# Kernel tuning notes

Hardware: AMD Instinct MI355X
Metric: run time of the kernel (lower is better)

Reference implementation:

```python
import math
import jax, jax.numpy as jnp
from jax import lax
import numpy as np

D_MODEL = 1024
BATCH = 16
SEQ = 256
DEPTH = 4
DEC_BATCH = 2
DEC_SEQ = 1024
PAST_LEN = 512

GRID_W = 64
D_MIX = D_MODEL
H_A = 4
DA = 64
H_B = 4
DB = 64
NA_ROWS = 8
NA_COLS = 16
NA_QCB = 16
NA_KCB = NA_QCB + NA_COLS
H_C = 4
DC = 64
CHUNK = 64
D_FF = 4 * D_MODEL
QBLK = 128
ROPE_BASE = 10000.0
EPS = 1e-5
ALPHA = (2 * DEPTH) ** 0.25
BETA = (8 * DEPTH) ** -0.25
A_QK = H_A * 2 * DA
A_V = H_A * 2 * DA
B_W = H_B * DB
C_W = H_C * DC
C_GATES = 4 * H_C
IN_SIZES = (A_QK, A_QK, A_V, B_W, B_W, B_W, C_W, C_W, C_W, C_W, C_GATES)
N_IN = A_QK * 2 + A_V + 3 * B_W + 4 * C_W + C_GATES


def layer_norm(x, g, b):
    xf = x.astype(jnp.float32)
    mu = jnp.mean(xf, -1, keepdims=True)
    var = jnp.mean(jnp.square(xf - mu), -1, keepdims=True)
    return ((xf - mu) * lax.rsqrt(var + EPS) * g.astype(jnp.float32) + b.astype(jnp.float32)).astype(x.dtype)


def head_rms(x, g):
    xf = x.astype(jnp.float32)
    return xf * lax.rsqrt(jnp.mean(xf * xf, -1, keepdims=True) + EPS) * g.astype(jnp.float32)


def merge_heads(x):
    b, h, n, d = x.shape
    return x.transpose(0, 2, 1, 3).reshape(b, n, h * d)


def split_proj(p, gate_bias):
    b, n, _ = p.shape
    offs = np.cumsum(IN_SIZES)[:-1].tolist()
    aq, ak, av, bq, bk, bv, cq, ck, cv, co, cg = jnp.split(p, offs, axis=-1)
    two = lambda t: t.reshape(b, n, H_A, 2, DA).transpose(0, 2, 1, 3, 4)
    heads = lambda t, h: t.reshape(b, n, h, -1).transpose(0, 2, 1, 3)
    gates = (cg + gate_bias).astype(jnp.float32).reshape(b, n, 4, H_C).transpose(0, 2, 3, 1)
    return (two(aq), two(ak), heads(av, H_A), heads(bq, H_B), heads(bk, H_B), heads(bv, H_B),
            heads(cq, H_C), heads(ck, H_C), heads(cv, H_C), heads(co, H_C), gates)


def map_query_blocks(fn, q):
    b, h, nq = q.shape[:3]
    nb = nq // QBLK
    qb = jnp.moveaxis(q.reshape(b, h, nb, QBLK, *q.shape[3:]), 2, 0)
    out = lax.map(fn, qb)
    return jnp.moveaxis(out, 0, 2).reshape(b, h, nq, -1)


def rope_1d(x, cos, sin):
    half = x.shape[-1] // 2
    x1, x2 = x[..., :half], x[..., half:]
    return jnp.concatenate([x1 * cos - x2 * sin, x1 * sin + x2 * cos], axis=-1)


def axial_rope(x):
    n = x.shape[2]
    dh = DA // 2
    nf = dh // 2
    freqs = ROPE_BASE ** (-jnp.arange(nf, dtype=jnp.float32) / nf)
    t = jnp.arange(n)
    row = (t // GRID_W).astype(jnp.float32)
    col = (t % GRID_W).astype(jnp.float32)
    ar = (row[:, None] * freqs).reshape(n, 1, nf)
    ac = (col[:, None] * freqs).reshape(n, 1, nf)
    xf = x.astype(jnp.float32)
    out = jnp.concatenate([rope_1d(xf[..., :dh], jnp.cos(ar), jnp.sin(ar)),
                           rope_1d(xf[..., dh:], jnp.cos(ac), jnp.sin(ac))], axis=-1)
    return out.astype(x.dtype)


def diff_lambda_value(lp, lam_init):
    lp = lp.astype(jnp.float32)
    return jnp.exp(jnp.sum(lp[0] * lp[1])) - jnp.exp(jnp.sum(lp[2] * lp[3])) + lam_init


def diff_attention(q, k, v, lam, g, lam_init):
    scale = DA ** -0.5

    def block(qb):
        s = jnp.einsum('bhqmd,bhkmd->bhmqk', qb, k).astype(jnp.float32) * scale
        p = jax.nn.softmax(s, axis=-1)
        a = p[:, :, 0] - lam * p[:, :, 1]
        return jnp.einsum('bhqk,bhkv->bhqv', a.astype(v.dtype), v)

    o = map_query_blocks(block, q)
    return (head_rms(o, g) * (1.0 - lam_init)).astype(v.dtype)


def dense_attention(q, k, v):
    scale = q.shape[-1] ** -0.5

    def block(qb):
        s = jnp.einsum('bhqd,bhkd->bhqk', qb, k).astype(jnp.float32) * scale
        p = jax.nn.softmax(s, axis=-1)
        return jnp.einsum('bhqk,bhkd->bhqd', p.astype(v.dtype), v)

    return map_query_blocks(block, q)


def neighbourhood_attention(q, k, v, ctx_k, ctx_v, rpb):
    b, h, n, d = q.shape
    rows = n // GRID_W
    kh = min(NA_ROWS, rows)
    ncb = GRID_W // NA_QCB
    r = jnp.arange(rows)
    key_rows = jnp.clip(r - kh // 2, 0, rows - kh)[:, None] + jnp.arange(kh)[None, :]
    qcol = jnp.arange(GRID_W).reshape(ncb, NA_QCB)
    win_start = jnp.clip(qcol - NA_COLS // 2, 0, GRID_W - NA_COLS)
    blk_start = jnp.clip(jnp.arange(ncb) * NA_QCB - NA_COLS // 2, 0, GRID_W - NA_KCB)
    key_cols = blk_start[:, None] + jnp.arange(NA_KCB)[None, :]
    kc = key_cols[:, None, :]
    valid = (kc >= win_start[..., None]) & (kc < win_start[..., None] + NA_COLS)
    dr = key_rows - r[:, None] + NA_ROWS - 1
    dc = kc - qcol[..., None] + NA_COLS - 1
    bias = jnp.take(jnp.take(rpb, dr, axis=1, mode='clip'), dc, axis=3, mode='clip').astype(jnp.float32)
    bias = jnp.where(valid, bias, -jnp.inf).transpose(0, 1, 3, 4, 2, 5)
    qg = q.reshape(b, h, rows, ncb, NA_QCB, d)
    gather = lambda t: jnp.take(jnp.take(t.reshape(b, h, rows, GRID_W, d), key_rows, axis=2), key_cols, axis=4)
    kg = gather(k)
    vg = gather(v)
    scale = d ** -0.5
    s_loc = jnp.einsum('bhrjcd,bhrijkd->bhrjcik', qg, kg).astype(jnp.float32) * scale + bias[None]
    nloc = kh * NA_KCB
    s_loc = s_loc.reshape(b, h, rows, ncb, NA_QCB, nloc)
    s_ctx = jnp.einsum('bhrjcd,bhld->bhrjcl', qg, ctx_k).astype(jnp.float32) * scale
    p = jax.nn.softmax(jnp.concatenate([s_loc, s_ctx], axis=-1), axis=-1).astype(v.dtype)
    p_loc = p[..., :nloc].reshape(b, h, rows, ncb, NA_QCB, kh, NA_KCB)
    o = (jnp.einsum('bhrjcik,bhrijkd->bhrjcd', p_loc, vg)
         + jnp.einsum('bhrjcl,bhld->bhrjcd', p[..., nloc:], ctx_v))
    return o.reshape(b, h, n, d)


def mlstm_chunked(q, k, v, ig, lf, c0, n0, m0):
    b, h, n, _ = q.shape
    nc = n // CHUNK
    chunks = lambda t: jnp.moveaxis(t.reshape(b, h, nc, CHUNK, *t.shape[3:]), 2, 0)
    tri = jnp.tril(jnp.ones((CHUNK, CHUNK), bool))

    def step(carry, xs):
        cm, nm, m = carry
        qc, kc, vc, ic, fc = xs
        bcum = jnp.cumsum(fc, axis=-1)
        dmat = jnp.where(tri, bcum[..., :, None] - bcum[..., None, :] + ic[..., None, :], -jnp.inf)
        inter = bcum + m[..., None]
        m_t = jnp.maximum(inter, jnp.max(dmat, -1))
        s = jnp.einsum('bhtd,bhsd->bhts', qc, kc) * jnp.exp(dmat - m_t[..., None])
        e = jnp.exp(inter - m_t)
        num = e[..., None] * jnp.einsum('bhtd,bhdv->bhtv', qc, cm) + jnp.einsum('bhts,bhsv->bhtv', s, vc)
        den = e * jnp.einsum('bhtd,bhd->bht', qc, nm) + jnp.sum(s, -1)
        hout = num / jnp.maximum(jnp.abs(den), jnp.exp(-m_t))[..., None]
        b_tot = bcum[..., -1]
        g = b_tot[..., None] - bcum + ic
        m_new = jnp.maximum(b_tot + m, jnp.max(g, -1))
        decay = jnp.exp(b_tot + m - m_new)
        wk = jnp.exp(g - m_new[..., None])
        c_new = decay[..., None, None] * cm + jnp.einsum('bhs,bhsd,bhsv->bhdv', wk, kc, vc)
        n_new = decay[..., None] * nm + jnp.einsum('bhs,bhsd->bhd', wk, kc)
        return (c_new, n_new, m_new), hout

    (cf, nf, mf), hs = lax.scan(step, (c0, n0, m0), tuple(chunks(t) for t in (q, k, v, ig, lf)))
    return jnp.moveaxis(hs, 0, 2).reshape(b, h, n, -1), cf, nf, mf


def mlstm_mix(q, k, v, o, gates, g, c0, n0, m0):
    f32 = jnp.float32
    qf = q.astype(f32) * DC ** -0.5
    kf, vf = k.astype(f32), v.astype(f32)
    c0, n0, m0 = c0.astype(f32), n0.astype(f32), m0.astype(f32)
    i_fw, f_fw, i_bw, f_bw = gates[:, 0], gates[:, 1], gates[:, 2], gates[:, 3]
    h_f, cf, nf, mf = mlstm_chunked(qf, kf, vf, i_fw, jax.nn.log_sigmoid(f_fw), c0[:, 0], n0[:, 0], m0[:, 0])
    flip = lambda t: jnp.flip(t, axis=2)
    h_b, cb, nb, mb = mlstm_chunked(flip(qf), flip(kf), flip(vf), flip(i_bw), flip(jax.nn.log_sigmoid(f_bw)),
                                    c0[:, 1], n0[:, 1], m0[:, 1])
    hsum = h_f + flip(h_b)
    out = head_rms(hsum, g[:, None, :]) * jax.nn.sigmoid(o.astype(f32))
    return (out.astype(q.dtype), jnp.stack([cf, cb], 1), jnp.stack([nf, nb], 1), jnp.stack([mf, mb], 1))


def adaln(cond, w, b):
    return jnp.split(jax.nn.silu(cond) @ w + b, 6, axis=-1)


def channel_mix(x, shift, scale, gate, w1, w2, g, b):
    hmod = x * (1 + scale) + shift
    y = jnp.square(jax.nn.relu(hmod @ w1)) @ w2
    return layer_norm(ALPHA * x + gate * y, g, b)


def context_mix(h, wi, gb, lam, lam_init, dg, mg):
    b, l, _ = h.shape
    aq, ak, av, bq, bk, bv, cq, ck, cv, co, gates = split_proj(h @ wi, gb)
    oa = diff_attention(aq, ak, av, lam, dg, lam_init)
    ob = dense_attention(bq, bk, bv)
    zc = jnp.zeros((b, 2, H_C, DC, DC), jnp.float32)
    zn = jnp.zeros((b, 2, H_C, DC), jnp.float32)
    zm = jnp.zeros((b, 2, H_C), jnp.float32)
    oc, sc, sn, sm = mlstm_mix(cq, ck, cv, co, gates, mg, zc, zn, zm)
    mix = jnp.concatenate([merge_heads(oa), merge_heads(ob), merge_heads(oc)], -1).astype(h.dtype)
    return mix, ak.reshape(b, H_A, l, 2 * DA), av, bk, bv, sc, sn, sm


def latent_mix(h, wi, gb, lam, lam_init, dg, mg, rpb, ca_k, ca_v, cb_k, cb_v, s_c, s_n, s_m):
    b = h.shape[0]
    aq, ak, av, bq, bk, bv, cq, ck, cv, co, gates = split_proj(h @ wi, gb)
    lc = ca_k.shape[2]
    ka = jnp.concatenate([ca_k.reshape(b, H_A, lc, 2, DA).astype(ak.dtype), axial_rope(ak)], axis=2)
    va = jnp.concatenate([ca_v.astype(av.dtype), av], axis=2)
    oa = diff_attention(axial_rope(aq), ka, va, lam, dg, lam_init)
    ob = neighbourhood_attention(bq, bk, bv, cb_k.astype(bk.dtype), cb_v.astype(bv.dtype), rpb)
    oc, _, _, _ = mlstm_mix(cq, ck, cv, co, gates, mg, s_c, s_n, s_m)
    return jnp.concatenate([merge_heads(oa), merge_heads(ob), merge_heads(oc)], -1).astype(h.dtype)


def setup_inputs(seed: int = 0) -> dict:
# ... rest of the reference not shown
```

## Files before the change

### kernel.hip

```cpp
#include <hip/hip_runtime.h>
#include <hip/hip_cooperative_groups.h>
#include <cstdio>
namespace cg = cooperative_groups;

#ifndef IM
#define IM 0xffff
#endif
#ifndef IM
#define IM 0xffff
#endif
#ifndef DUPM
#define DUPM 0
#endif
#ifndef PHM
#define PHM 0xffff
#endif
#ifndef SINGLE_LAUNCH
#define SINGLE_LAUNCH 1
#endif

#define LAS __attribute__((address_space(3)))
typedef unsigned short bf16_t;
typedef __attribute__((ext_vector_type(8))) short bf16x8;
typedef __attribute__((ext_vector_type(4))) short bf16x4;
typedef __attribute__((ext_vector_type(4))) float f32x4;
#define DI __device__ __forceinline__

constexpr int NTOK = 6144, NCTX = 4096, DM = 1024, NIN = 3344, NINP = 3456, DFF = 4096;
constexpr float ALPHA = 1.681792830507429f;
constexpr float LOG2E = 1.4426950408889634f;
constexpr float LN_EPS = 1e-5f;

constexpr size_t al256(size_t x) { return (x + 255) & ~(size_t)255; }
constexpr size_t OFF_WT_IN = 0;
constexpr size_t OFF_WT_OUT = OFF_WT_IN + al256((size_t)4 * NINP * DM * 2);
constexpr size_t OFF_WT_1 = OFF_WT_OUT + al256((size_t)4 * DM * DM * 2);
constexpr size_t OFF_WT_2 = OFF_WT_1 + al256((size_t)4 * DFF * DM * 2);
constexpr size_t OFF_MOD = OFF_WT_2 + al256((size_t)4 * DFF * DM * 2);
constexpr size_t OFF_X = OFF_MOD + al256((size_t)4 * 3 * 6144 * 4);
constexpr size_t OFF_H = OFF_X + al256((size_t)NTOK * DM * 4);
constexpr size_t OFF_P = OFF_H + al256((size_t)NTOK * DM * 2);
constexpr size_t OFF_PT_AV = OFF_P + al256((size_t)NTOK * NIN * 2);
constexpr size_t OFF_PT_BV = OFF_PT_AV + al256((size_t)NTOK * 512 * 2);
constexpr size_t OFF_PT_CV = OFF_PT_BV + al256((size_t)NTOK * 256 * 2);
constexpr size_t OFF_PT_CK = OFF_PT_CV + al256((size_t)NTOK * 256 * 2);
constexpr size_t OFF_G = OFF_PT_CK + al256((size_t)NTOK * 256 * 2);
constexpr size_t OFF_MIX = OFF_G + al256((size_t)NTOK * 16 * 4);
constexpr size_t OFF_Y = OFF_MIX + al256((size_t)NTOK * DM * 2);
constexpr size_t OFF_U = OFF_Y + al256((size_t)NTOK * DM * 4);
constexpr size_t OFF_CAK = OFF_U + al256((size_t)NTOK * DFF * 2);
constexpr size_t OFF_CAVT = OFF_CAK + al256((size_t)32 * 512 * 128 * 2);
constexpr size_t OFF_CBK = OFF_CAVT + al256((size_t)32 * 512 * 128 * 2);
constexpr size_t OFF_CBVT = OFF_CBK + al256((size_t)32 * 512 * 64 * 2);
constexpr size_t OFF_C0T = OFF_CBVT + al256((size_t)32 * 512 * 64 * 2);
constexpr size_t OFF_ROPE = OFF_C0T + al256((size_t)64 * 64 * 64 * 2);
constexpr size_t OFF_LAM = OFF_ROPE + al256((size_t)2 * 1024 * 4);
constexpr size_t OFF_BAR = OFF_LAM + 256;
constexpr size_t OFF_LNCNT = OFF_BAR + 13824;
constexpr size_t OFF_STATS = OFF_BAR + 16384;
constexpr size_t WS_END = OFF_STATS + (size_t)NTOK * 16 * 8;

constexpr size_t O_YP = 0, O_YS = 4194304, O_AK = 6291456, O_AV = 14680064, O_BK = 23068672, O_BV = 27262976,
                 O_NC = 31457280, O_NN = 33554432, O_NM = 33587200;

struct Params {
    const float* x_prompt; const float* x_sample; const float* cache_a_k; const float* cache_a_v;
    const float* cache_b_k; const float* cache_b_v; const float* state_c; const float* state_n;
    const float* state_m; const float* c; const float* c_ctx; const float* w_in; const float* gate_bias;
    const float* diff_lambda; const float* diff_norm_g; const float* nat_rpb; const float* mlstm_norm_g;
    const float* w_out; const float* ada_w; const float* ada_b; const float* ln1_g; const float* ln1_b;
    const float* ln2_g; const float* ln2_b; const float* w_mlp1; const float* w_mlp2;
    float* out; unsigned char* ws; int ph_lo; int ph_hi;
};

DI int opaque_v(int x) { asm volatile("" : "+v"(x)); return x; }
DI int opaque_s(int x) { x = __builtin_amdgcn_readfirstlane(x); asm volatile("" : "+s"(x)); return x; }
DI size_t opaque_zero() { size_t z = 0; asm volatile("" : "+s"(z)); return z; }
DI unsigned char* opaque_ws(unsigned char* w) { return w + opaque_zero(); }
DI float* opaque_out(float* w) { return w + opaque_zero(); }
DI unsigned short f2bf(float x) { unsigned u = __float_as_uint(x); u += 0x7fffu + ((u >> 16) & 1u); return (unsigned short)(u >> 16); }
DI float bf2f(unsigned short h) { return __uint_as_float(((unsigned)h) << 16); }
DI unsigned pack2(float a, float b) { return (unsigned)f2bf(a) | ((unsigned)f2bf(b) << 16); }
DI f32x4 mfma16(bf16x8 a, bf16x8 b, f32x4 c) { return __builtin_amdgcn_mfma_f32_16x16x32_bf16(a, b, c, 0, 0, 0); }
DI float fexp2(float x) { return __builtin_amdgcn_exp2f(x); }
DI bf16x8 pack8(float a0, float a1, float a2, float a3, float a4, float a5, float a6, float a7) {
    uint4 u; u.x = pack2(a0, a1); u.y = pack2(a2, a3); u.z = pack2(a4, a5); u.w = pack2(a6, a7);
    return __builtin_bit_cast(bf16x8, u);
}
DI bf16x8 cat4(bf16x4 a, bf16x4 b) { return __builtin_shufflevector(a, b, 0, 1, 2, 3, 4, 5, 6, 7); }
DI float wave_sum(float v) {
#pragma unroll
    for (int o = 32; o > 0; o >>= 1) v += __shfl_xor(v, o);
    return v;
}
DI float grp_sum(float v) { v += __shfl_xor(v, 16); v += __shfl_xor(v, 32); return v; }
DI float grp_max(float v) { v = fmaxf(v, __shfl_xor(v, 16)); v = fmaxf(v, __shfl_xor(v, 32)); return v; }

DI void transpose_job(const float* __restrict__ src, bf16_t* __restrict__ dst, int R, int C, int Cpad, int nmat, float* tile, bool blocked = false) {
    const int tid = threadIdx.x;
    const int rt = R >> 6, ct = Cpad >> 6, per = rt * ct, total = per * nmat;
    for (int it = blockIdx.x; it < total; it += gridDim.x) {
        const int mat = it / per, rem = it - mat * per;
        const int r0 = (rem / ct) << 6, c0 = (rem % ct) << 6;
        const float* s = src + (size_t)mat * R * C;
        bf16_t* d = dst + (size_t)mat * Cpad * R;
#pragma unroll
        for (int i = 0; i < 4; ++i) {
            const int r = (tid >> 4) + 16 * i, c = (tid & 15) * 4;
            float4 v = make_float4(0.f, 0.f, 0.f, 0.f);
            if (c0 + c < C) v = *(const float4*)(s + (size_t)(r0 + r) * C + c0 + c);
            tile[r * 65 + c + 0] = v.x; tile[r * 65 + c + 1] = v.y; tile[r * 65 + c + 2] = v.z; tile[r * 65 + c + 3] = v.w;
// ... 350 lines not shown
struct UnitFrags { bf16x8 k[NMAP][2][2]; bf16x8 v[DV / 16]; };

template <int NMAP, int DV>
struct TileGeom {
    static constexpr int KROW = NMAP * 128, KBYTES = 64 * KROW, VUNIT = DV * 64, TBYTES = KBYTES + 2 * VUNIT;
};
DI int kswz(int row) { return (row & 3) | (((row >> 3) & 3) << 2); }

template <int NMAP, int DV>
DI void stage_tile(unsigned char* buf, const bf16_t* kg, int kstride, const bf16_t* vg, int vunit, int wave, int lane) {
    typedef TileGeom<NMAP, DV> TG;
    if (NMAP == 2) {
#pragma unroll
        for (int j = 0; j < 4; ++j) {
            const int jj = wave * 4 + j, row = jj * 4 + (lane >> 4), lc = (lane & 15) ^ kswz(row);
            __builtin_amdgcn_global_load_lds((const unsigned*)(kg + (size_t)row * kstride + lc * 8), (LAS unsigned*)(buf + jj * 1024), 16, 0, 0);
        }
    } else {
#pragma unroll
        for (int j = 0; j < 2; ++j) {
            const int jj = wave * 2 + j, row = jj * 8 + (lane >> 3), lc = (lane & 7) ^ (kswz(row) >> 1);
            __builtin_amdgcn_global_load_lds((const unsigned*)(kg + (size_t)row * kstride + lc * 8), (LAS unsigned*)(buf + jj * 1024), 16, 0, 0);
        }
    }
    constexpr int VI = TG::VUNIT / 1024, PER = 2 * VI / 4;
#pragma unroll
    for (int j = 0; j < PER; ++j) {
        const int jj = wave * PER + j, unit = jj / VI, piece = jj % VI;
        __builtin_amdgcn_global_load_lds((const unsigned*)(vg + (size_t)unit * vunit + piece * 512 + lane * 8),
                                         (LAS unsigned*)(buf + TG::KBYTES + jj * 1024), 16, 0, 0);
    }
}

template <int NMAP, int DV>
DI void lds_unit(UnitFrags<NMAP, DV>& f, const unsigned char* buf, int rowbase, int voff, int lr, int g) {
    typedef TileGeom<NMAP, DV> TG;
#pragma unroll
    for (int b = 0; b < 2; ++b) {
        const int row = rowbase + (lr >> 2) * 8 + (lr & 3) + 4 * b, sw = kswz(row);
        if (NMAP == 2) {
#pragma unroll
            for (int m = 0; m < NMAP; ++m)
#pragma unroll
                for (int kk = 0; kk < 2; ++kk) f.k[m][b][kk] = *(const bf16x8*)(buf + row * 256 + (((m * 8 + kk * 4 + g) ^ sw) << 4));
        } else {
#pragma unroll
            for (int kk = 0; kk < 2; ++kk) f.k[0][b][kk] = *(const bf16x8*)(buf + row * 128 + (((kk * 4 + g) ^ (sw >> 1)) << 4));
        }
    }
#pragma unroll
    for (int vb = 0; vb < DV / 16; ++vb) f.v[vb] = *(const bf16x8*)(buf + TG::KBYTES + voff + (vb * 16 + lr) * 64);
}

template <int NMAP, int DV, class SrcFn, class CompFn>
DI void tile_pipeline(unsigned char* tiles, int nt, int wave, int lane, SrcFn src, CompFn comp) {
    typedef TileGeom<NMAP, DV> TG;
    {
        const bf16_t *kg, *vg; int ks, vu;
        src(0, kg, ks, vg, vu);
        stage_tile<NMAP, DV>(tiles, kg, ks, vg, vu, wave, lane);
    }
    asm volatile("s_waitcnt vmcnt(0)" ::: "memory");
    __syncthreads();
    for (int t = 0; t < nt; ++t) {
        unsigned char* cur = tiles + (t & 1) * TG::TBYTES;
        if (t + 1 < nt) {
            const bf16_t *kg, *vg; int ks, vu;
            src(t + 1, kg, ks, vg, vu);
            stage_tile<NMAP, DV>(tiles + ((t + 1) & 1) * TG::TBYTES, kg, ks, vg, vu, wave, lane);
        }
        comp(t, cur);
        asm volatile("s_waitcnt vmcnt(0)" ::: "memory");
        __syncthreads();
    }
}

template <int NMAP, int DV, bool HASBIAS>
DI void compute_unit(AttnSt<NMAP, DV>& st, const UnitFrags<NMAP, DV>& f, const bf16x8 (&qf)[NMAP][2], float sc, const float (&bias)[8]) {
    bf16x8 pk[NMAP];
#pragma unroll
    for (int m = 0; m < NMAP; ++m) {
        f32x4 sa = (f32x4){0.f, 0.f, 0.f, 0.f}, sb = sa;
        sa = mfma16(f.k[m][0][0], qf[m][0], sa); sa = mfma16(f.k[m][0][1], qf[m][1], sa);
        sb = mfma16(f.k[m][1][0], qf[m][0], sb); sb = mfma16(f.k[m][1][1], qf[m][1], sb);
        float s[8];
#pragma unroll
        for (int j = 0; j < 4; ++j) { s[j] = sa[j] * sc; s[4 + j] = sb[j] * sc; }
        if (HASBIAS) {
#pragma unroll
            for (int j = 0; j < 8; ++j) s[j] += bias[j];
        }
        float mx = fmaxf(fmaxf(fmaxf(s[0], s[1]), fmaxf(s[2], s[3])), fmaxf(fmaxf(s[4], s[5]), fmaxf(s[6], s[7])));
        mx = grp_max(mx);
        const float mnew = fmaxf(st.m[m], mx);
        const float alpha = fexp2(st.m[m] - mnew);
        float ps = 0.f;
#pragma unroll
        for (int j = 0; j < 8; ++j) { s[j] = fexp2(s[j] - mnew); ps += s[j]; }
        st.l[m] = st.l[m] * alpha + ps; st.m[m] = mnew;
#pragma unroll
        for (int vb = 0; vb < DV / 16; ++vb) st.O[m][vb] *= alpha;
        pk[m] = pack8(s[0], s[1], s[2], s[3], s[4], s[5], s[6], s[7]);
    }
#pragma unroll
    for (int vb = 0; vb < DV / 16; ++vb) {
#pragma unroll
// ... 27 lines not shown
#pragma unroll
            for (int kk = 0; kk < 2; ++kk) qf[m][kk] = *(const bf16x8*)(qp + m * 64 + kk * 32);
    }
    AttnSt<2, 128> st;
    attn_init<2, 128>(st);
    const float sc = 0.125f * LOG2E;
    const size_t hb = (size_t)((seq * 4 + l) * 4 + h);
    const bf16_t* kc = (const bf16_t*)(ws_ + OFF_CAK) + hb * 512 * 128;
    const bf16_t* vc = (const bf16_t*)(ws_ + OFF_CAVT) + hb * 128 * 512;
    const bf16_t* kn = P + (size_t)tok0 * NIN + 512 + h * 128;
    const bf16_t* vn = (const bf16_t*)(ws_ + OFF_PT_AV) + (size_t)tok0 * 512 + (size_t)(h * 128) * 32;
    const int ncache = LAT ? 8 : 0;
    __syncthreads();
    tile_pipeline<2, 128>(smem, ncache + nseq / 64, wave, lane,
        [&](int t, const bf16_t*& kg, int& ks, const bf16_t*& vg, int& vu) {
            if (t < ncache) { kg = kc + (size_t)t * 64 * 128; ks = 128; vg = vc + (size_t)(2 * t) * 128 * 32; vu = 128 * 32; }
            else { const int tt = t - ncache; kg = kn + (size_t)tt * 64 * NIN; ks = NIN; vg = vn + (size_t)(2 * tt) * 512 * 32; vu = 512 * 32; }
        },
        [&](int t, const unsigned char* buf) {
            const float nob[8] = {0.f, 0.f, 0.f, 0.f, 0.f, 0.f, 0.f, 0.f};
#pragma unroll 1
            for (int half = 0; half < 2; ++half) {
                UnitFrags<2, 128> f;
                lds_unit<2, 128>(f, buf, 32 * half, half * TileGeom<2, 128>::VUNIT + g * 16, lr, g);
                compute_unit<2, 128, false>(st, f, qf, sc, nob);
            }
        });
    const float inv0 = 1.f / grp_sum(st.l[0]), inv1 = 1.f / grp_sum(st.l[1]);
    const float* lamp = (const float*)(ws_ + OFF_LAM);
    const float lam = lamp[l * 2], lam_init = lamp[l * 2 + 1];
    const float c1 = lam * inv1;
    float ss = 0.f;
#pragma unroll
    for (int vb = 0; vb < 8; ++vb)
#pragma unroll
        for (int i = 0; i < 4; ++i) {
            const float o = st.O[0][vb][i] * inv0 - st.O[1][vb][i] * c1;
            st.O[0][vb][i] = o; ss += o * o;
        }
    ss = grp_sum(ss);
    const float r = rsqrtf(ss * (1.f / 128.f) + LN_EPS) * (1.f - lam_init);
    bf16_t* MIX = (bf16_t*)(ws_ + OFF_MIX) + (size_t)(tok0 + q0 + lr) * 1024 + h * 128;
    const float* gn = p.diff_norm_g + l * 128;
#pragma unroll
    for (int vb = 0; vb < 8; ++vb) {
        const int v = vb * 16 + 4 * g;
        const float4 g4 = *(const float4*)(gn + v);
        uint2 o; o.x = pack2(st.O[0][vb][0] * r * g4.x, st.O[0][vb][1] * r * g4.y);
        o.y = pack2(st.O[0][vb][2] * r * g4.z, st.O[0][vb][3] * r * g4.w);
        *(uint2*)(MIX + v) = o;
    }
}

DI void item_dense(const Params& pin, int seq, int h, int qt, unsigned char* smem, int wave, int lane) {
    const Params& p = pin; unsigned char* const ws_ = opaque_ws(pin.ws); float* const out_ = opaque_out(pin.out); lane = opaque_v(lane); wave = opaque_s(wave);
    const int lr = lane & 15, g = lane >> 4;
    const int tok0 = seq * 256;
    const bf16_t* P = (const bf16_t*)(ws_ + OFF_P);
    const int q0 = qt * 64 + wave * 16;
    bf16x8 qf[1][2];
    {
        const bf16_t* qp = P + (size_t)(tok0 + q0 + lr) * NIN + 1536 + h * 64 + 8 * g;
        qf[0][0] = *(const bf16x8*)(qp); qf[0][1] = *(const bf16x8*)(qp + 32);
    }
    AttnSt<1, 64> st;
    attn_init<1, 64>(st);
    const bf16_t* kn = P + (size_t)tok0 * NIN + 1792 + h * 64;
    const bf16_t* vn = (const bf16_t*)(ws_ + OFF_PT_BV) + (size_t)tok0 * 256 + (size_t)(h * 64) * 32;
    const float sc = 0.125f * LOG2E;
    __syncthreads();
    tile_pipeline<1, 64>(smem, 4, wave, lane,
        [&](int t, const bf16_t*& kg, int& ks, const bf16_t*& vg, int& vu) {
            kg = kn + (size_t)t * 64 * NIN; ks = NIN; vg = vn + (size_t)(2 * t) * 256 * 32; vu = 256 * 32;
        },
        [&](int t, const unsigned char* buf) {
            const float nob[8] = {0.f, 0.f, 0.f, 0.f, 0.f, 0.f, 0.f, 0.f};
#pragma unroll
            for (int half = 0; half < 2; ++half) {
                UnitFrags<1, 64> f;
                lds_unit<1, 64>(f, buf, 32 * half, half * TileGeom<1, 64>::VUNIT + g * 16, lr, g);
                compute_unit<1, 64, false>(st, f, qf, sc, nob);
            }
        });
    const float inv = 1.f / grp_sum(st.l[0]);
    bf16_t* MIX = (bf16_t*)(ws_ + OFF_MIX) + (size_t)(tok0 + q0 + lr) * 1024 + 512 + h * 64;
#pragma unroll
    for (int vb = 0; vb < 4; ++vb) {
        uint2 o; o.x = pack2(st.O[0][vb][0] * inv, st.O[0][vb][1] * inv); o.y = pack2(st.O[0][vb][2] * inv, st.O[0][vb][3] * inv);
        *(uint2*)(MIX + vb * 16 + 4 * g) = o;
    }
}

DI void item_na(const Params& pin, int l, int sb, int h, int r, unsigned char* smem, int wave, int lane) {
    const Params& p = pin; unsigned char* const ws_ = opaque_ws(pin.ws); float* const out_ = opaque_out(pin.out); lane = opaque_v(lane); wave = opaque_s(wave);
    const int lr = lane & 15, g = lane >> 4;
    const int tok0 = NCTX + sb * 1024;
    const bf16_t* P = (const bf16_t*)(ws_ + OFF_P);
    const int qc = wave * 16 + lr;
    const int q0 = r * 64 + wave * 16;
    bf16x8 qf[1][2];
    {
        const bf16_t* qp = P + (size_t)(tok0 + q0 + lr) * NIN + 1536 + h * 64 + 8 * g;
        qf[0][0] = *(const bf16x8*)(qp); qf[0][1] = *(const bf16x8*)(qp + 32);
    }
    AttnSt<1, 64> st;
    attn_init<1, 64>(st);
// ... 17 lines not shown
            if (t < 8) {
                const float nob[8] = {0.f, 0.f, 0.f, 0.f, 0.f, 0.f, 0.f, 0.f};
#pragma unroll
                for (int half = 0; half < 2; ++half) {
                    UnitFrags<1, 64> f;
                    lds_unit<1, 64>(f, buf, 32 * half, half * TileGeom<1, 64>::VUNIT + g * 16, lr, g);
                    compute_unit<1, 64, false>(st, f, qf, sc, nob);
                }
            } else {
                const int kr = kr0 + t - 8;
                const int nl = bs + 8 * g;
                UnitFrags<1, 64> f;
                lds_unit<1, 64>(f, buf, bs, (nl >> 5) * TileGeom<1, 64>::VUNIT + (nl & 31) * 2, lr, g);
                float bias[8];
                const float* rrow = rpb + (kr - r + 7) * 31;
#pragma unroll
                for (int j = 0; j < 8; ++j) {
                    const int kcol = bs + 8 * g + j;
                    const bool valid = (kcol >= wstart) && (kcol < wstart + 16);
                    const int dc = min(max(kcol - qc + 15, 0), 30);
                    bias[j] = valid ? rrow[dc] * LOG2E : -INFINITY;
                }
                compute_unit<1, 64, true>(st, f, qf, sc, bias);
            }
        });
    const float inv = 1.f / grp_sum(st.l[0]);
    bf16_t* MIX = (bf16_t*)(ws_ + OFF_MIX) + (size_t)(tok0 + q0 + lr) * 1024 + 512 + h * 64;
#pragma unroll
    for (int vb = 0; vb < 4; ++vb) {
        uint2 o; o.x = pack2(st.O[0][vb][0] * inv, st.O[0][vb][1] * inv); o.y = pack2(st.O[0][vb][2] * inv, st.O[0][vb][3] * inv);
        *(uint2*)(MIX + vb * 16 + 4 * g) = o;
    }
}

DI float wave_excl_sum(float v, int lane) {
    float x = v;
#pragma unroll
    for (int d = 1; d < 64; d <<= 1) { const float y = __shfl_up(x, d); if (lane >= d) x += y; }
    return x - v;
}
DI float wave_excl_max(float v, int lane, float init) {
    float x = v;
#pragma unroll
    for (int d = 1; d < 64; d <<= 1) { const float y = __shfl_up(x, d); if (lane >= d) x = fmaxf(x, y); }
    const float ex = __shfl_up(x, 1);
    return lane == 0 ? init : fmaxf(init, ex);
}
DI void mlstm_scan(const float* __restrict__ G, int h, int nseq, int dir, float* aA, float* MA, float* FA, float m0, int lane) {
    const int per = nseq >> 6;
    float run = 0.f;
    for (int e = 0; e < per; ++e) {
        const int idx = lane * per + e, pos = dir ? nseq - 1 - idx : idx;
        const float f = G[(size_t)pos * 16 + (dir ? 12 : 4) + h];
        const float lf = fminf(f, 0.f) - log1pf(expf(-fabsf(f)));
        run += lf; FA[pos] = run;
    }
    const float off = wave_excl_sum(run, lane);
    float rmax = -INFINITY;
    for (int e = 0; e < per; ++e) {
        const int idx = lane * per + e, pos = dir ? nseq - 1 - idx : idx;
        const float F = FA[pos] + off; FA[pos] = F;
        const float a = G[(size_t)pos * 16 + (dir ? 8 : 0) + h] - F;
        aA[pos] = a; rmax = fmaxf(rmax, a); MA[pos] = rmax;
    }
    const float pre = wave_excl_max(rmax, lane, m0);
    for (int e = 0; e < per; ++e) {
        const int idx = lane * per + e, pos = dir ? nseq - 1 - idx : idx;
        MA[pos] = fmaxf(MA[pos], pre);
    }
}

DI void mlstm_unit(f32x4 (&O)[4], float& den, int dir, int t, const bf16x8 (&qf)[2], const UnitFrags<1, 64>& f, const float* aA, float Mt, int key0, int g) {
    f32x4 sa = (f32x4){0.f, 0.f, 0.f, 0.f}, sb = sa;
    sa = mfma16(f.k[0][0][0], qf[0], sa); sa = mfma16(f.k[0][0][1], qf[1], sa);
    sb = mfma16(f.k[0][1][0], qf[0], sb); sb = mfma16(f.k[0][1][1], qf[1], sb);
    const float4 a0 = *(const float4*)(aA + key0 + 8 * g), a1 = *(const float4*)(aA + key0 + 8 * g + 4);
    const float av[8] = {a0.x, a0.y, a0.z, a0.w, a1.x, a1.y, a1.z, a1.w};
    float pv[8];
#pragma unroll
    for (int j = 0; j < 8; ++j) {
        const int key = key0 + 8 * g + j;
        const bool ok = dir ? (key >= t) : (key <= t);
        const float w = ok ? fexp2((av[j] - Mt) * LOG2E) : 0.f;
        const float sv = (j < 4) ? sa[j & 3] : sb[j & 3];
        pv[j] = sv * 0.125f * w;
        den += pv[j];
    }
    const bf16x8 pk = pack8(pv[0], pv[1], pv[2], pv[3], pv[4], pv[5], pv[6], pv[7]);
#pragma unroll
    for (int vb = 0; vb < 4; ++vb) O[vb] = mfma16(f.v[vb], pk, O[vb]);
}

template <bool LAT>
DI void item_mlstm(const Params& pin, int l, int seq, int h, int qt, unsigned char* smem, int wave, int lane) {
    const Params& p = pin; unsigned char* const ws_ = opaque_ws(pin.ws); float* const out_ = opaque_out(pin.out); lane = opaque_v(lane); wave = opaque_s(wave);
    const int lr = lane & 15, g = lane >> 4;
    const int nseq = LAT ? 1024 : 256;
    const int tok0 = LAT ? NCTX + seq * 1024 : seq * 256;
    float* aF = (float*)smem; float* MF = aF + 1024; float* FF = MF + 1024;
    float* aB = FF + 1024; float* MB = aB + 1024; float* FB = MB + 1024;
    unsigned char* tiles = smem + 24576;
    const float* G = (const float*)(ws_ + OFF_G) + (size_t)tok0 * 16;
    float m0f = 0.f, m0b = 0.f;
    const int sidx_f = ((seq * 4 + l) * 2 + 0) * 4 + h, sidx_b = ((seq * 4 + l) * 2 + 1) * 4 + h;
    if (LAT) { m0f = p.state_m[sidx_f]; m0b = p.state_m[sidx_b]; }
    __syncthreads();
    if (wave == 0) mlstm_scan(G, h, nseq, 0, aF, MF, FF, m0f, lane);
// ... 53 lines not shown
                for (int vb = 0; vb < 4; ++vb) {
                    const bf16_t* cp = c0t + (size_t)vb * 16 * 64 + u2 * 32;
                    const bf16x8 cf = cat4(*(const bf16x4*)(cp), *(const bf16x4*)(cp + 16));
                    if (dir) Ob[vb] = mfma16(cf, pk, Ob[vb]); else Of[vb] = mfma16(cf, pk, Of[vb]);
                }
            }
            if (dir) denb += dacc; else denf += dacc;
        }
    }
    denf = grp_sum(denf); denb = grp_sum(denb);
    const float rf = 1.f / fmaxf(fabsf(denf), expf(-(Ff + Mf)));
    const float rb = 1.f / fmaxf(fabsf(denb), expf(-(Fb + Mb)));
    float ss = 0.f;
#pragma unroll
    for (int vb = 0; vb < 4; ++vb)
#pragma unroll
        for (int i = 0; i < 4; ++i) { const float hs = Of[vb][i] * rf + Ob[vb][i] * rb; Of[vb][i] = hs; ss += hs * hs; }
    ss = grp_sum(ss);
    const float rn = rsqrtf(ss * (1.f / 64.f) + LN_EPS);
    const float* gn = p.mlstm_norm_g + (size_t)(l * 4 + h) * 64;
    const bf16_t* op = P + (size_t)(tok0 + t) * NIN + 3072 + h * 64;
    bf16_t* MIX = (bf16_t*)(ws_ + OFF_MIX) + (size_t)(tok0 + t) * 1024 + 768 + h * 64;
#pragma unroll
    for (int vb = 0; vb < 4; ++vb) {
        const int v = vb * 16 + 4 * g;
        const float4 g4 = *(const float4*)(gn + v);
        const bf16x4 o4 = *(const bf16x4*)(op + v);
        float sg[4];
#pragma unroll
        for (int i = 0; i < 4; ++i) sg[i] = 1.f / (1.f + __expf(-bf2f((unsigned short)o4[i])));
        uint2 o; o.x = pack2(Of[vb][0] * rn * g4.x * sg[0], Of[vb][1] * rn * g4.y * sg[1]);
        o.y = pack2(Of[vb][2] * rn * g4.z * sg[2], Of[vb][3] * rn * g4.w * sg[3]);
        *(uint2*)(MIX + v) = o;
    }
}

DI void item_mlstm_state(const Params& pin, int l, int b, int h, int dir, unsigned char* smem, int wave, int lane) {
    const Params& p = pin; unsigned char* const ws_ = opaque_ws(pin.ws); float* const out_ = opaque_out(pin.out); lane = opaque_v(lane); wave = opaque_s(wave);
    const int lr = lane & 15, g = lane >> 4;
    const int tok0 = b * 256;
    float* aA = (float*)smem; float* MA = aA + 1024; float* FA = MA + 1024;
    const float* G = (const float*)(ws_ + OFF_G) + (size_t)tok0 * 16;
    __syncthreads();
    if (wave == 0) mlstm_scan(G, h, 256, dir, aA, MA, FA, 0.f, lane);
    __syncthreads();
    const float Mfin = dir ? MA[0] : MA[255];
    const float Ffin = dir ? FA[0] : FA[255];
    const bf16_t* KT = (const bf16_t*)(ws_ + OFF_PT_CK) + (size_t)tok0 * 256 + (size_t)(h * 64 + wave * 16 + lr) * 32 + 8 * g;
    const bf16_t* VT = (const bf16_t*)(ws_ + OFF_PT_CV) + (size_t)tok0 * 256 + (size_t)(h * 64 + lr) * 32 + 8 * g;
    f32x4 C[4];
#pragma unroll
    for (int vb = 0; vb < 4; ++vb) C[vb] = (f32x4){0.f, 0.f, 0.f, 0.f};
    float nacc = 0.f;
    for (int u = 0; u < 8; ++u) {
        const int s0 = u * 32;
        const bf16x8 kf = *(const bf16x8*)(KT + (size_t)u * 256 * 32);
        const float4 a0 = *(const float4*)(aA + s0 + 8 * g), a1 = *(const float4*)(aA + s0 + 8 * g + 4);
        const float av[8] = {a0.x, a0.y, a0.z, a0.w, a1.x, a1.y, a1.z, a1.w};
        float kw[8];
#pragma unroll
        for (int j = 0; j < 8; ++j) { kw[j] = bf2f((unsigned short)kf[j]) * fexp2((av[j] - Mfin) * LOG2E); nacc += kw[j]; }
        const bf16x8 af = pack8(kw[0], kw[1], kw[2], kw[3], kw[4], kw[5], kw[6], kw[7]);
#pragma unroll
        for (int vb = 0; vb < 4; ++vb) {
            const bf16x8 vf = *(const bf16x8*)(VT + (size_t)u * 256 * 32 + vb * 16 * 32);
            C[vb] = mfma16(af, vf, C[vb]);
        }
    }
    const size_t sidx = (size_t)((b * 4 + l) * 2 + dir) * 4 + h;
    float* oc = out_ + O_NC + sidx * 4096;
#pragma unroll
    for (int vb = 0; vb < 4; ++vb)
#pragma unroll
        for (int i = 0; i < 4; ++i) oc[(wave * 16 + 4 * g + i) * 64 + vb * 16 + lr] = C[vb][i];
    nacc = grp_sum(nacc);
    if (g == 0) out_[O_NN + sidx * 64 + wave * 16 + lr] = nacc;
    if (wave == 0 && lane == 0) out_[O_NM + sidx] = Ffin + Mfin;
}

DI void mixer_phase(const Params& p, int l, unsigned char* smem) {
    const int tid_ = opaque_v(threadIdx.x); const int lane = tid_ & 63, wave = tid_ >> 6;
    for (int it = blockIdx.x; it < 1280; it += gridDim.x) {
        if (it < 128) { if (IM & 1) item_diffattn<true>(p, l, it >> 6, (it >> 4) & 3, it & 15, smem, wave, lane); }
        else if (it < 256) { const int i = it - 128; if (IM & 2) item_mlstm<true>(p, l, i >> 6, (i >> 4) & 3, i & 15, smem, wave, lane); }
        else if (it < 384) { const int i = it - 256; if (IM & 4) item_na(p, l, i >> 6, (i >> 4) & 3, i & 15, smem, wave, lane); }
        else if (it < 640) { const int i = it - 384; if (IM & 8) item_diffattn<false>(p, l, i >> 4, (i >> 2) & 3, i & 3, smem, wave, lane); }
        else if (it < 896) { const int i = it - 640; if (IM & 16) item_mlstm<false>(p, l, i >> 4, (i >> 2) & 3, i & 3, smem, wave, lane); }
        else if (it < 1152) { const int i = it - 896; if (IM & 32) item_dense(p, i >> 4, (i >> 2) & 3, i & 3, smem, wave, lane); }
        else { const int i = it - 1152; if (IM & 64) item_mlstm_state(p, l, i >> 3, (i >> 1) & 3, i & 1, smem, wave, lane); }
    }
}

#define XB_TMO      128
#define XB_XCNT(j)  (256  + 64 * (j))
#define XB_XSUB(j)  (1280 + 64 * (j))
#define XB_XGEN(j)  (2304 + 64 * (j))
#define XB_TOP      3328
#define XB_TOPGEN   3392
#define XCD_BAR_WORDS 3456
#define XB_SPIN_CAP (1u << 18)

__device__ __forceinline__ unsigned xb_ld(unsigned* p)              { return __hip_atomic_load(p, __ATOMIC_RELAXED, __HIP_MEMORY_SCOPE_AGENT); }
__device__ __forceinline__ unsigned xb_add(unsigned* p, unsigned v) { return __hip_atomic_fetch_add(p, v, __ATOMIC_RELAXED, __HIP_MEMORY_SCOPE_AGENT); }
__device__ __forceinline__ unsigned xb_xcc_id() { return (unsigned)__builtin_amdgcn_s_getreg((3 << 11) | 20) & 0xFu; }
#define XB_SPIN(cond, bar) do { unsigned _sp = 0; while (cond) { __builtin_amdgcn_s_sleep(1); \
    if ((++_sp & 255u) == 0u) { if (xb_ld(&(bar)[XB_TMO])) break; if (_sp > XB_SPIN_CAP) { atomicAdd(&(bar)[XB_TMO], 1u); break; } } } } while (0)

struct XcdBarrier {
    unsigned* bar; unsigned x;
    volatile LAS unsigned* st;
};

__device__ __forceinline__ XcdBarrier xcd_barrier_post(unsigned* bar, volatile LAS unsigned* st) {
    XcdBarrier b; b.bar = bar; b.x = xb_xcc_id(); b.st = st;
    if (threadIdx.x == 0) (void)xb_add(&bar[XB_XCNT(b.x)], 1u);
    return b;
}
__device__ __forceinline__ void xcd_barrier_complete(unsigned* bar, unsigned x, unsigned& nloc, unsigned& nx) {
    const unsigned G = gridDim.x * gridDim.y * gridDim.z;
    unsigned sum, cnt, mine, sp = 0u;
    for (;;) {
        sum = 0u; cnt = 0u; mine = 0u;
#pragma unroll
        for (unsigned j = 0; j < 16; ++j) { const unsigned c = xb_ld(&bar[XB_XCNT(j)]); sum += c; cnt += (c > 0u) ? 1u : 0u; mine = (j == x) ? c : mine; }
        if (sum == G) break;
        __builtin_amdgcn_s_sleep(1);
        if ((++sp & 255u) == 0u) { if (xb_ld(&bar[XB_TMO])) break; if (sp > XB_SPIN_CAP) { atomicAdd(&bar[XB_TMO], 1u); break; } }
    }
    nloc = mine > 0u ? mine : 1u; nx = cnt > 0u ? cnt : 1u;
}

__device__ __forceinline__ void xcd_barrier(const XcdBarrier& b) {
    asm volatile("s_waitcnt vmcnt(0)" ::: "memory");
    __syncthreads();
    if (threadIdx.x == 0) {
        unsigned* bar = b.bar;
        __builtin_amdgcn_s_waitcnt(0);
        unsigned nloc = b.st[0], nx = b.st[1];
        if (nloc == 0u) { xcd_barrier_complete(bar, b.x, nloc, nx); b.st[0] = nloc; b.st[1] = nx; }
        const unsigned old = xb_add(&bar[XB_XSUB(b.x)], 1u);
        const unsigned gen = old / nloc;
        if (old + 1u == (gen + 1u) * nloc) {
            __builtin_amdgcn_fence(__ATOMIC_RELEASE, "agent");
            asm volatile("s_waitcnt vmcnt(0)" ::: "memory");
            const unsigned og = xb_add(&bar[XB_TOP], 1u);
            const unsigned tg = og / nx;
            if (og + 1u == (tg + 1u) * nx) xb_add(&bar[XB_TOPGEN], 1u);
            else XB_SPIN(xb_ld(&bar[XB_TOPGEN]) == tg, bar);
            __builtin_amdgcn_fence(__ATOMIC_ACQUIRE, "agent");
            xb_add(&bar[XB_XGEN(b.x)], 1u);
            asm volatile("s_waitcnt vmcnt(0)" ::: "memory");
        } else {
            XB_SPIN(xb_ld(&bar[XB_XGEN(b.x)]) == gen, bar);
            __builtin_amdgcn_fence(__ATOMIC_ACQUIRE, "agent");
            asm volatile("s_waitcnt vmcnt(0)" ::: "memory");
        }
    }
    __syncthreads();
}


constexpr int N_PHASES = 2 + 5 * 4;

__global__ void __launch_bounds__(256, 2) fwd_kernel(Params p) {
    __shared__ __attribute__((aligned(16))) unsigned char smem[66560 + 16];
    if (threadIdx.x == 0) *(uint4*)(smem + 66560) = make_uint4(0u, 0u, 0u, 0u);
    __syncthreads();
    XcdBarrier xb = xcd_barrier_post((unsigned*)(p.ws + OFF_BAR), (volatile LAS unsigned*)(smem + 66560));
    for (int ph = p.ph_lo; ph < p.ph_hi; ++ph) {
        if (ph > p.ph_lo) {
            if (p.ph_hi > 1000) cg::this_grid().sync();
            xcd_barrier(xb);
        }
        const int l = ph < 2 ? 0 : (ph - 2) / 5, s = ph < 2 ? ph - 2 : (ph - 2) % 5;
        const int bit = 1 << (s + 2);
        const int reps = (DUPM & bit) ? 2 : 1;
        for (int rep = 0; rep < reps; ++rep) {
            if (rep) __syncthreads();
            if (s == -2) prep0(p, smem);
            else if (s == -1) prep1(p);
            else if (s == 0) gemm_phase<EPI_INPROJ>(p, l, OFF_H, OFF_WT_IN + (size_t)l * NINP * DM * 2, NINP / 128, 1024, 0, smem);
            else if (s == 1) mixer_phase(p, l, smem);
            else if (s == 2) gemm_phase<EPI_LN1>(p, l, OFF_MIX, OFF_WT_OUT + (size_t)l * DM * DM * 2, 8, 1024, 1024, smem);
            else if (s == 3) gemm_phase<EPI_RELU2>(p, l, OFF_H, OFF_WT_1 + (size_t)l * DFF * DM * 2, 32, 1024, 4096, smem);
            else gemm_phase<EPI_LN2>(p, l, OFF_U, OFF_WT_2 + (size_t)l * DM * DFF * 2, 8, 4096, 1024, smem);
        }
    }
}

extern "C" void kernel_launch(void* const* d_in, const int* in_sizes, int n_in, void* d_out, int out_size, void* d_ws, size_t ws_size,
                              hipStream_t stream) {
    static int grid = 0;
    if (grid == 0) {
        if (n_in != 26 || ws_size < WS_END) { fprintf(stderr, "kernel_launch: unexpected n_in %d / ws %zu (need %zu)\n", n_in, ws_size, (size_t)WS_END); grid = -1; return; }
        int dev = 0, cus = 0, per_cu = 0;
        hipGetDevice(&dev);
        hipDeviceGetAttribute(&cus, hipDeviceAttributeMultiprocessorCount, dev);
        hipOccupancyMaxActiveBlocksPerMultiprocessor(&per_cu, (const void*)fwd_kernel, 256, 0);
        if (per_cu < 1) per_cu = 1;
        if (per_cu > 2) per_cu = 2;
        grid = cus * per_cu;
        if (grid < 384) { fprintf(stderr, "kernel_launch: grid %d < 384 resident workgroups needed by the fused LayerNorm exchange\n", grid); grid = -1; return; }
    }
    if (grid < 0) return;
    Params p{};
    const float** pp = (const float**)&p;
    for (int i = 0; i < 26; ++i) pp[i] = (const float*)d_in[i];
    p.out = (float*)d_out; p.ws = (unsigned char*)d_ws;
    (void)hipMemsetAsync((unsigned char*)d_ws + OFF_BAR, 0, 16384, stream);
#if SINGLE_LAUNCH
    p.ph_lo = 0; p.ph_hi = N_PHASES;
    void* args[] = {&p};
    hipError_t e = hipLaunchCooperativeKernel((const void*)fwd_kernel, dim3(grid), dim3(256), args, 0, stream);
    if (e != hipSuccess) fprintf(stderr, "cooperative launch failed: %s (grid %d)\n", hipGetErrorString(e), grid);
#else
    for (int ph = 0; ph < N_PHASES; ++ph) {
        p.ph_lo = ph; p.ph_hi = ph + 1;
        void* args[] = {&p};
// ... 6 lines not shown
```

Before: 1.744 ms.

## Use atomic work queue for mixer items and split latent diff-attention by map

Replaces static grid-stride assignment of mixer items with a global atomic counter, so blocks pull work dynamically and long latent items are scheduled first. Latent differential attention is split into finer items where each wave handles one of the two attention maps, combined through shared memory. The mLSTM scan switches to fast exp/log intrinsics and a state loop gets an unroll pragma. Risks include atomic contention, reliance on the per-layer counter being zeroed, and small precision changes.

```diff
diff --git a/kernel.hip b/kernel.hip
--- a/kernel.hip
+++ b/kernel.hip
@@ -57,6 +57,7 @@
 constexpr size_t OFF_LAM = OFF_ROPE + al256((size_t)2 * 1024 * 4);
 constexpr size_t OFF_BAR = OFF_LAM + 256;
 constexpr size_t OFF_LNCNT = OFF_BAR + 13824;
+constexpr size_t OFF_MIXCTR = OFF_BAR + 15360;
 constexpr size_t OFF_STATS = OFF_BAR + 16384;
 constexpr size_t WS_END = OFF_STATS + (size_t)NTOK * 16 * 8;
 
@@ -513,6 +514,19 @@
     for (int vb = 0; vb < DV / 16; ++vb) f.v[vb] = *(const bf16x8*)(buf + TG::KBYTES + voff + (vb * 16 + lr) * 64);
 }
 
+template <int DV>
+DI void lds_unit_sel(UnitFrags<1, DV>& f, const unsigned char* buf, int rowbase, int voff, int lr, int g, int msel) {
+    typedef TileGeom<2, DV> TG;
+#pragma unroll
+    for (int b = 0; b < 2; ++b) {
+        const int row = rowbase + (lr >> 2) * 8 + (lr & 3) + 4 * b, sw = kswz(row);
+#pragma unroll
+        for (int kk = 0; kk < 2; ++kk) f.k[0][b][kk] = *(const bf16x8*)(buf + row * 256 + (((msel * 8 + kk * 4 + g) ^ sw) << 4));
+    }
+#pragma unroll
+    for (int vb = 0; vb < DV / 16; ++vb) f.v[vb] = *(const bf16x8*)(buf + TG::KBYTES + voff + (vb * 16 + lr) * 64);
+}
+
 template <int NMAP, int DV, class SrcFn, class CompFn>
 DI void tile_pipeline(unsigned char* tiles, int nt, int wave, int lane, SrcFn src, CompFn comp) {
     typedef TileGeom<NMAP, DV> TG;
@@ -646,6 +660,75 @@
     }
 }
 
+DI void item_diffattn_lat(const Params& pin, int l, int seq, int h, int qt32, unsigned char* smem, int wave, int lane) {
+    const Params& p = pin; unsigned char* const ws_ = opaque_ws(pin.ws); float* const out_ = opaque_out(pin.out); lane = opaque_v(lane); wave = opaque_s(wave);
+    const int lr = lane & 15, g = lane >> 4;
+    const int tok0 = NCTX + seq * 1024;
+    const bf16_t* P = (const bf16_t*)(ws_ + OFF_P);
+    const int msel = wave & 1;
+    const int q0 = qt32 * 32 + (wave >> 1) * 16;
+    bf16x8 qf[1][2];
+    {
+        const bf16_t* qp = P + (size_t)(tok0 + q0 + lr) * NIN + h * 128 + msel * 64 + 8 * g;
+        qf[0][0] = *(const bf16x8*)(qp); qf[0][1] = *(const bf16x8*)(qp + 32);
+    }
+    AttnSt<1, 128> st;
+    attn_init<1, 128>(st);
+    const float sc = 0.125f * LOG2E;
+    const size_t hb = (size_t)((seq * 4 + l) * 4 + h);
+    const bf16_t* kc = (const bf16_t*)(ws_ + OFF_CAK) + hb * 512 * 128;
+    const bf16_t* vc = (const bf16_t*)(ws_ + OFF_CAVT) + hb * 128 * 512;
+    const bf16_t* kn = P + (size_t)tok0 * NIN + 512 + h * 128;
+    const bf16_t* vn = (const bf16_t*)(ws_ + OFF_PT_AV) + (size_t)tok0 * 512 + (size_t)(h * 128) * 32;
+    __syncthreads();
+    tile_pipeline<2, 128>(smem, 24, wave, lane,
+        [&](int t, const bf16_t*& kg, int& ks, const bf16_t*& vg, int& vu) {
+            if (t < 8) { kg = kc + (size_t)t * 64 * 128; ks = 128; vg = vc + (size_t)(2 * t) * 128 * 32; vu = 128 * 32; }
+            else { const int tt = t - 8; kg = kn + (size_t)tt * 64 * NIN; ks = NIN; vg = vn + (size_t)(2 * tt) * 512 * 32; vu = 512 * 32; }
+        },
+        [&](int t, const unsigned char* buf) {
+            const float nob[8] = {0.f, 0.f, 0.f, 0.f, 0.f, 0.f, 0.f, 0.f};
+#pragma unroll
+            for (int half = 0; half < 2; ++half) {
+                UnitFrags<1, 128> f;
+                lds_unit_sel<128>(f, buf, 32 * half, half * TileGeom<2, 128>::VUNIT + g * 16, lr, g, msel);
+                compute_unit<1, 128, false>(st, f, qf, sc, nob);
+            }
+        });
+    const float* lamp = (const float*)(ws_ + OFF_LAM);
+    const float lam = lamp[l * 2], lam_init = lamp[l * 2 + 1];
+    const float inv = (msel ? lam : 1.f) / grp_sum(st.l[0]);
+    float* xb = (float*)smem + (wave >> 1) * 32 * 64 + lane;
+    if (msel) {
+#pragma unroll
+        for (int vb = 0; vb < 8; ++vb)
+#pragma unroll
+            for (int i = 0; i < 4; ++i) xb[(vb * 4 + i) * 64] = st.O[0][vb][i] * inv;
+    }
+    __syncthreads();
+    if (msel) return;
+    float ss = 0.f;
+#pragma unroll
+    for (int vb = 0; vb < 8; ++vb)
+#pragma unroll
+        for (int i = 0; i < 4; ++i) {
+            const float o = st.O[0][vb][i] * inv - xb[(vb * 4 + i) * 64];
+            st.O[0][vb][i] = o; ss += o * o;
+        }
+    ss = grp_sum(ss);
+    const float r = rsqrtf(ss * (1.f / 128.f) + LN_EPS) * (1.f - lam_init);
+    bf16_t* MIX = (bf16_t*)(ws_ + OFF_MIX) + (size_t)(tok0 + q0 + lr) * 1024 + h * 128;
+    const float* gn = p.diff_norm_g + l * 128;
+#pragma unroll
+    for (int vb = 0; vb < 8; ++vb) {
+        const int v = vb * 16 + 4 * g;
+        const float4 g4 = *(const float4*)(gn + v);
+        uint2 o; o.x = pack2(st.O[0][vb][0] * r * g4.x, st.O[0][vb][1] * r * g4.y);
+        o.y = pack2(st.O[0][vb][2] * r * g4.z, st.O[0][vb][3] * r * g4.w);
+        *(uint2*)(MIX + v) = o;
+    }
+}
+
 DI void item_dense(const Params& pin, int seq, int h, int qt, unsigned char* smem, int wave, int lane) {
     const Params& p = pin; unsigned char* const ws_ = opaque_ws(pin.ws); float* const out_ = opaque_out(pin.out); lane = opaque_v(lane); wave = opaque_s(wave);
     const int lr = lane & 15, g = lane >> 4;
@@ -769,7 +852,7 @@
     for (int e = 0; e < per; ++e) {
         const int idx = lane * per + e, pos = dir ? nseq - 1 - idx : idx;
         const float f = G[(size_t)pos * 16 + (dir ? 12 : 4) + h];
-        const float lf = fminf(f, 0.f) - log1pf(expf(-fabsf(f)));
+        const float lf = fminf(f, 0.f) - __logf(1.f + __expf(-fabsf(f)));
         run += lf; FA[pos] = run;
     }
     const float off = wave_excl_sum(run, lane);
@@ -929,6 +1012,7 @@
 #pragma unroll
     for (int vb = 0; vb < 4; ++vb) C[vb] = (f32x4){0.f, 0.f, 0.f, 0.f};
     float nacc = 0.f;
+#pragma unroll 4
     for (int u = 0; u < 8; ++u) {
         const int s0 = u * 32;
         const bf16x8 kf = *(const bf16x8*)(KT + (size_t)u * 256 * 32);
@@ -957,14 +1041,21 @@
 
 DI void mixer_phase(const Params& p, int l, unsigned char* smem) {
     const int tid_ = opaque_v(threadIdx.x); const int lane = tid_ & 63, wave = tid_ >> 6;
-    for (int it = blockIdx.x; it < 1280; it += gridDim.x) {
-        if (it < 128) { if (IM & 1) item_diffattn<true>(p, l, it >> 6, (it >> 4) & 3, it & 15, smem, wave, lane); }
-        else if (it < 256) { const int i = it - 128; if (IM & 2) item_mlstm<true>(p, l, i >> 6, (i >> 4) & 3, i & 15, smem, wave, lane); }
-        else if (it < 384) { const int i = it - 256; if (IM & 4) item_na(p, l, i >> 6, (i >> 4) & 3, i & 15, smem, wave, lane); }
-        else if (it < 640) { const int i = it - 384; if (IM & 8) item_diffattn<false>(p, l, i >> 4, (i >> 2) & 3, i & 3, smem, wave, lane); }
-        else if (it < 896) { const int i = it - 640; if (IM & 16) item_mlstm<false>(p, l, i >> 4, (i >> 2) & 3, i & 3, smem, wave, lane); }
-        else if (it < 1152) { const int i = it - 896; if (IM & 32) item_dense(p, i >> 4, (i >> 2) & 3, i & 3, smem, wave, lane); }
-        else { const int i = it - 1152; if (IM & 64) item_mlstm_state(p, l, i >> 3, (i >> 1) & 3, i & 1, smem, wave, lane); }
+    unsigned* ctr = (unsigned*)(p.ws + OFF_MIXCTR) + l;
+    volatile unsigned* slot = (volatile unsigned*)(smem + 66560 + 16);
+    for (;;) {
+        __syncthreads();
+        if (tid_ == 0) *slot = __hip_atomic_fetch_add(ctr, 1u, __ATOMIC_RELAXED, __HIP_MEMORY_SCOPE_AGENT);
+        __syncthreads();
+        const int it = (int)*slot;
+        if (it >= 1408) break;
+        if (it < 256) { item_diffattn_lat(p, l, it >> 7, (it >> 5) & 3, it & 31, smem, wave, lane); }
+        else if (it < 384) { const int i = it - 256; item_mlstm<true>(p, l, i >> 6, (i >> 4) & 3, i & 15, smem, wave, lane); }
+        else if (it < 512) { const int i = it - 384; item_mlstm_state(p, l, i >> 3, (i >> 1) & 3, i & 1, smem, wave, lane); }
+        else if (it < 640) { const int i = it - 512; item_na(p, l, i >> 6, (i >> 4) & 3, i & 15, smem, wave, lane); }
+        else if (it < 896) { const int i = it - 640; item_diffattn<false>(p, l, i >> 4, (i >> 2) & 3, i & 3, smem, wave, lane); }
+        else if (it < 1152) { const int i = it - 896; item_mlstm<false>(p, l, i >> 4, (i >> 2) & 3, i & 3, smem, wave, lane); }
+        else { const int i = it - 1152; item_dense(p, i >> 4, (i >> 2) & 3, i & 3, smem, wave, lane); }
     }
 }
 
@@ -1040,7 +1131,7 @@
 constexpr int N_PHASES = 2 + 5 * 4;
 
 __global__ void __launch_bounds__(256, 2) fwd_kernel(Params p) {
-    __shared__ __attribute__((aligned(16))) unsigned char smem[66560 + 16];
+    __shared__ __attribute__((aligned(16))) unsigned char smem[66560 + 32];
     if (threadIdx.x == 0) *(uint4*)(smem + 66560) = make_uint4(0u, 0u, 0u, 0u);
     __syncthreads();
     XcdBarrier xb = xcd_barrier_post((unsigned*)(p.ws + OFF_BAR), (volatile LAS unsigned*)(smem + 66560));
```

Measured after the change: 1.715 ms. Within noise of the previous version (-1.7%).
